# Kernel optimization log

Hardware: AMD Instinct MI355X
Metric: run time of the kernel (lower is better)

The kernel has to match this reference:

```python
"""Two-layer interleaved hybrid streaming-encoder trunk (chunk-causal, CHUNK = 64 frames).

Layer i uses token mixer (i mod 2):
  mixer 0: chunked spatial gating unit (gMLP style), 128-position blocks, 8 channel groups,
           each with its own block-causal 128x128 position-mixing matrix.
  mixer 1: multi-head latent attention (DeepSeek-V3 style) with low-rank q / kv latents and a
           decoupled rotary key shared by all heads; block-causal chunk mask, 128-query sweep.
Every layer is a Conformer macaron:
  x += 1/2 SwiGLU(RMSNorm(x)); x += mixer(RMSNorm(x)); x += 1/2 SwiGLU(RMSNorm(x))
and the trunk ends with one RMSNorm.

Inputs:  x (BATCH, SEQ, D_MODEL) float32, positions (BATCH, SEQ) int32 absolute stream positions.
Output:  (BATCH, SEQ, D_MODEL).
"""
import jax, jax.numpy as jnp
from jax import lax

D_MODEL = 2048
BATCH = 2
SEQ = 8192
DEPTH = 2

CHUNK = 64
N_MIXERS = 2
N_A_LAYERS = (DEPTH + 1) // 2
N_B_LAYERS = DEPTH // 2
EPS = 1e-6

D_FF = 5632

SGU_BLOCK = 128
SGU_WIDTH = 2 * D_MODEL
SGU_GROUPS = 8
SGU_GROUP_DIM = SGU_WIDTH // SGU_GROUPS

MLA_HEADS = 16
Q_LORA = 512
KV_LORA = 512
QK_NOPE = 128
QK_ROPE = 64
V_DIM = 128
QK_DIM = QK_NOPE + QK_ROPE
ROPE_THETA = 10000.0
Q_BLOCK = 128


def rmsnorm(x, g):
    xf = x.astype(jnp.float32)
    y = xf * lax.rsqrt(jnp.mean(xf * xf, axis=-1, keepdims=True) + EPS)
    return (y * g.astype(jnp.float32)).astype(x.dtype)


def layernorm(x, g, b):
    xf = x.astype(jnp.float32)
    mu = jnp.mean(xf, axis=-1, keepdims=True)
    var = jnp.mean(jnp.square(xf - mu), axis=-1, keepdims=True)
    y = (xf - mu) * lax.rsqrt(var + EPS)
    return (y * g.astype(jnp.float32) + b.astype(jnp.float32)).astype(x.dtype)


def swiglu(h, w_in, w_out):
    gate, up = jnp.split(h @ w_in, 2, axis=-1)
    return (jax.nn.silu(gate) * up) @ w_out


def rope(x, positions):
    half = x.shape[-1] // 2
    inv_freq = 1.0 / (ROPE_THETA ** (jnp.arange(half, dtype=jnp.float32) / half))
    ang = positions.astype(jnp.float32)[..., None] * inv_freq
    cos = jnp.cos(ang)[:, :, None, :]
    sin = jnp.sin(ang)[:, :, None, :]
    xf = x.astype(jnp.float32)
    x1, x2 = xf[..., :half], xf[..., half:]
    out = jnp.concatenate([x1 * cos - x2 * sin, x1 * sin + x2 * cos], axis=-1)
    return out.astype(x.dtype)


def sgu_mixer(h, w_in, v_gain, v_bias, w_spatial, b_spatial, w_out):
    B, S, _ = h.shape
    uv = jax.nn.gelu(h @ w_in)
    u, v = jnp.split(uv, 2, axis=-1)
    v = layernorm(v, v_gain, v_bias)
    nb = S // SGU_BLOCK
    v = v.reshape(B, nb, SGU_BLOCK, SGU_GROUPS, SGU_GROUP_DIM)
    pos_chunk = jnp.arange(SGU_BLOCK) // CHUNK
    mask = pos_chunk[:, None] >= pos_chunk[None, :]
    ws = jnp.where(mask[None], w_spatial, jnp.zeros_like(w_spatial))
    mixed = jnp.einsum('gij,bnjgc->bnigc', ws, v)
    mixed = mixed + b_spatial.T[None, None, :, :, None]
    gated = u * mixed.reshape(B, S, SGU_WIDTH)
    return gated @ w_out


def mla_mixer(h, positions, w_in, q_norm_g, w_q_up, kv_norm_g, w_kv_up, w_out):
    B, S, _ = h.shape
    proj = h @ w_in
    q_lat, kv_lat, k_rope = jnp.split(proj, [Q_LORA, Q_LORA + KV_LORA], axis=-1)
    q = (rmsnorm(q_lat, q_norm_g) @ w_q_up).reshape(B, S, MLA_HEADS, QK_DIM)
    q = jnp.concatenate([q[..., :QK_NOPE], rope(q[..., QK_NOPE:], positions)], axis=-1)
    q = q * (QK_DIM ** -0.5)
    k_rope = rope(k_rope[:, :, None, :], positions)
    kv = (rmsnorm(kv_lat, kv_norm_g) @ w_kv_up).reshape(B, S, MLA_HEADS, QK_NOPE + V_DIM)
    k_nope, v = kv[..., :QK_NOPE], kv[..., QK_NOPE:]
    k = jnp.concatenate(
        [k_nope, jnp.broadcast_to(k_rope, (B, S, MLA_HEADS, QK_ROPE))], axis=-1)

    nq = S // Q_BLOCK
    q_blocks = q.reshape(B, nq, Q_BLOCK, MLA_HEADS, QK_DIM).transpose(1, 0, 2, 3, 4)
    key_chunk = jnp.arange(S) // CHUNK

    def attend(args):
        qb, idx = args
        q_chunk = (idx * Q_BLOCK + jnp.arange(Q_BLOCK)) // CHUNK
        mask = key_chunk[None, :] <= q_chunk[:, None]
        s = jnp.einsum('bqhd,bkhd->bhqk', qb, k).astype(jnp.float32)
        s = jnp.where(mask[None, None], s, -jnp.inf)
        p = jax.nn.softmax(s, axis=-1).astype(v.dtype)
        return jnp.einsum('bhqk,bkhd->bqhd', p, v)

    o = lax.map(attend, (q_blocks, jnp.arange(nq)))
    o = o.transpose(1, 0, 2, 3, 4).reshape(B, S, MLA_HEADS * V_DIM)
    return o @ w_out


def setup_inputs(seed: int = 0) -> dict:
    key = jax.random.key(seed)
    ks = jax.random.split(key, 24)

    def nrm(k, shape, scale):
        return jax.random.normal(k, shape, jnp.float32) * scale

    def gain(k, shape):
        return 1.0 + 0.02 * jax.random.normal(k, shape, jnp.float32)

    x = jax.random.normal(ks[0], (BATCH, SEQ, D_MODEL), jnp.float32)
    offset = jax.random.randint(ks[1], (BATCH, 1), 0, 4096, dtype=jnp.int32)
    positions = offset + jnp.arange(SEQ, dtype=jnp.int32)[None, :]
    return {
        "x": x,
        "positions": positions,
        "ln_ffn1": gain(ks[2], (DEPTH, D_MODEL)),
        "ffn1_w_in": nrm(ks[3], (DEPTH, D_MODEL, 2 * D_FF), D_MODEL ** -0.5),
        "ffn1_w_out": nrm(ks[4], (DEPTH, D_FF, D_MODEL), D_FF ** -0.5),
        "ln_mix": gain(ks[5], (DEPTH, D_MODEL)),
        "ln_ffn2": gain(ks[6], (DEPTH, D_MODEL)),
        "ffn2_w_in": nrm(ks[7], (DEPTH, D_MODEL, 2 * D_FF), D_MODEL ** -0.5),
        "ffn2_w_out": nrm(ks[8], (DEPTH, D_FF, D_MODEL), D_FF ** -0.5),
        "sgu_w_in": nrm(ks[9], (N_A_LAYERS, D_MODEL, 2 * SGU_WIDTH), D_MODEL ** -0.5),
        "sgu_v_gain": gain(ks[10], (N_A_LAYERS, SGU_WIDTH)),
        "sgu_v_bias": nrm(ks[11], (N_A_LAYERS, SGU_WIDTH), 0.02),
        "sgu_w_spatial": nrm(ks[12], (N_A_LAYERS, SGU_GROUPS, SGU_BLOCK, SGU_BLOCK), SGU_BLOCK ** -0.5),
        "sgu_b_spatial": gain(ks[13], (N_A_LAYERS, SGU_GROUPS, SGU_BLOCK)),
        "sgu_w_out": nrm(ks[14], (N_A_LAYERS, SGU_WIDTH, D_MODEL), SGU_WIDTH ** -0.5),
        "mla_w_in": nrm(ks[15], (N_B_LAYERS, D_MODEL, Q_LORA + KV_LORA + QK_ROPE), D_MODEL ** -0.5),
        "mla_q_norm": gain(ks[16], (N_B_LAYERS, Q_LORA)),
        "mla_w_q_up": nrm(ks[17], (N_B_LAYERS, Q_LORA, MLA_HEADS * QK_DIM), Q_LORA ** -0.5),
        "mla_kv_norm": gain(ks[18], (N_B_LAYERS, KV_LORA)),
        "mla_w_kv_up": nrm(ks[19], (N_B_LAYERS, KV_LORA, MLA_HEADS * (QK_NOPE + V_DIM)), KV_LORA ** -0.5),
        "mla_w_out": nrm(ks[20], (N_B_LAYERS, MLA_HEADS * V_DIM, D_MODEL), (MLA_HEADS * V_DIM) ** -0.5),
        "ln_final": gain(ks[21], (D_MODEL,)),
    }


def reference(x, positions, ln_ffn1, ffn1_w_in, ffn1_w_out, ln_mix, ln_ffn2, ffn2_w_in, ffn2_w_out,
              sgu_w_in, sgu_v_gain, sgu_v_bias, sgu_w_spatial, sgu_b_spatial, sgu_w_out,
              mla_w_in, mla_q_norm, mla_w_q_up, mla_kv_norm, mla_w_kv_up, mla_w_out, ln_final):
    for i in range(DEPTH):
        x = x + 0.5 * swiglu(rmsnorm(x, ln_ffn1[i]), ffn1_w_in[i], ffn1_w_out[i])
        h = rmsnorm(x, ln_mix[i])
        j = i // N_MIXERS
        if i % N_MIXERS == 0:
            x = x + sgu_mixer(h, sgu_w_in[j], sgu_v_gain[j], sgu_v_bias[j],
                              sgu_w_spatial[j], sgu_b_spatial[j], sgu_w_out[j])
        else:
            x = x + mla_mixer(h, positions, mla_w_in[j], mla_q_norm[j], mla_w_q_up[j],
                              mla_kv_norm[j], mla_w_kv_up[j], mla_w_out[j])
        x = x + 0.5 * swiglu(rmsnorm(x, ln_ffn2[i]), ffn2_w_in[i], ffn2_w_out[i])
    return rmsnorm(x, ln_final)
```

## Files before the change

kernel.hip:

```cpp
#include <hip/hip_runtime.h>
#include <hip/hip_cooperative_groups.h>
#include <cstdio>
#include <cstdint>
namespace cg = cooperative_groups;
constexpr int NWAVES = 8, NTHR = 512;
constexpr int M = 16384, SEQ = 8192, DM = 2048, FF = 5632, SW = 4096;
constexpr int NH = 16, QKD = 192, MLA_IN = 1088, MLA_INP = 1280, QUP_N = 3072, KVUP_N = 4096;
constexpr float EPS = 1e-6f;
constexpr float C2 = 0.07216878364870322f * 1.4426950408889634f;

constexpr size_t MiB = 1u << 20;
constexpr size_t WS_ROPE = 1 * MiB;
constexpr size_t WS_RSS = 5 * MiB, RSS_SZ = 131072, WS_QSS = WS_RSS + 7 * RSS_SZ, WS_KVSS = WS_QSS + RSS_SZ, WS_VSUM = WS_KVSS + RSS_SZ, WS_VSQ = WS_VSUM + RSS_SZ, WS_STAT_END = WS_VSQ + RSS_SZ;
constexpr size_t WS_WFI = 8 * MiB, WFI_SZ = 44 * MiB, WS_WFO = 184 * MiB, WFO_SZ = 22 * MiB;
constexpr size_t WS_WSI = 272 * MiB, WS_WSO = 304 * MiB, WS_WMI = 320 * MiB, WS_WQU = 325 * MiB, WS_WKV = 328 * MiB, WS_WMO = 332 * MiB;
constexpr size_t WS_XN = 340 * MiB, WS_BIG = 404 * MiB, WS_PROJ = 660 * MiB, WS_O = 700 * MiB, WS_KR = 764 * MiB, WS_END = 766 * MiB;
constexpr int LDS_BYTES = 147456;

#define GAS __attribute__((address_space(1)))
#define KARG_U64(i) (((const volatile unsigned long long __attribute__((address_space(4)))*)__builtin_amdgcn_kernarg_segment_ptr())[(i)])
#define KARG_PTR(i) ((const void*)(const GAS void*)KARG_U64(i))
#define KARG_INT(i) (((const volatile int __attribute__((address_space(4)))*)__builtin_amdgcn_kernarg_segment_ptr())[48 + (i)])
#define IN_F(i) ((const float*)KARG_PTR(i))
#define OUT_P ((float*)KARG_PTR(22))
#define WS_P ((unsigned char*)KARG_PTR(23))
typedef unsigned long long u64_t;
__device__ __forceinline__ void stat_add(u64_t* p, float v) { atomicAdd(p, (u64_t)__float2ll_rn(v * 16777216.0f)); }
__device__ __forceinline__ float stat_get(u64_t v) { return (float)(long long)v * (1.0f / 16777216.0f); }
__device__ __forceinline__ float xrow_sum(float v) {
    { auto r = __builtin_amdgcn_permlane16_swap(__float_as_uint(v), __float_as_uint(v), false, false); v = __uint_as_float(r[0]) + __uint_as_float(r[1]); }
    { auto r = __builtin_amdgcn_permlane32_swap(__float_as_uint(v), __float_as_uint(v), false, false); v = __uint_as_float(r[0]) + __uint_as_float(r[1]); }
    return v;
}
namespace pg8 {
#define PG8_LAS __attribute__((address_space(3)))
typedef unsigned short bf16_t;
typedef short bf16x8 __attribute__((ext_vector_type(8)));
typedef float f32x4 __attribute__((ext_vector_type(4)));
typedef unsigned u32x4 __attribute__((ext_vector_type(4)));
typedef unsigned u32x2 __attribute__((ext_vector_type(2)));
constexpr int BM = 256, BK = 64, HALF = 128, HTB = HALF * BK * 2  , STAGE_BYTES = 8 * HTB, NXCD = 8, WGM = 8;

__host__ __device__ __forceinline__ int lds_byte(int r, int c) { const int st = (r >> 4) * 2 + (c >> 5), rr = r & 15, cc = c & 31, ob = rr * 64 + cc * 2; return st * 1024 + (ob ^ (((ob >> 9) & 1) << 5)); }
__host__ __device__ __forceinline__ void stage_rc(int b, int& R, int& C) { const int st = b / 1024, sb = b % 1024, swz = sb ^ (((sb >> 9) & 1) << 5); R = (st >> 1) * 16 + swz / 64; C = (st & 1) * 32 + (swz % 64) / 2; }
__host__ __device__ __forceinline__ int perm32(int rho) { const int n = rho >> 4, i = rho & 15; return 8 * (i >> 2) + 4 * n + (i & 3); }

struct Unit { int pm, pn; };
struct Gemm { const bf16_t* A; const bf16_t* Bt; int M, N, K, lda; };

struct StaticOrder {
    int nM, nN, nwg, G, c;
    __host__ __device__ void init(int M, int N, int G_, int c_) { nM = M / BM; nN = N / BM; nwg = nM * nN; G = G_; c = c_; }
    __host__ __device__ bool next(int i, Unit& u) const {
        const long L = (long)i * G + c; if (L >= nwg) return false;
        int wgid = (int)L; { const int q = nwg / NXCD, r = nwg % NXCD, xcd = wgid % NXCD, off = wgid / NXCD; wgid = (xcd < r ? xcd * (q + 1) : r * (q + 1) + (xcd - r) * q) + off; }
        const int nig = WGM * nN, gid = wgid / nig, fm = gid * WGM, gsz = (nM - fm) < WGM ? (nM - fm) : WGM;
        u.pm = fm + ((wgid % nig) % gsz); u.pn = (wgid % nig) / gsz; return true;
    }
    __device__ __forceinline__ void a_ready(const Unit&) const {}
    __device__ __forceinline__ void done(const Unit&) const {}
};

__device__ __forceinline__ unsigned cvt_pk_bf16(float lo, float hi) { unsigned r; asm volatile("v_cvt_pk_bf16_f32 %0, %1, %2" : "=v"(r) : "v"(lo), "v"(hi)); return r; }
typedef float f32x2 __attribute__((ext_vector_type(2)));
__device__ __forceinline__ float fast_sigmoid(float x) { return __builtin_amdgcn_rcpf(1.0f + __builtin_amdgcn_exp2f(-1.4426950408889634f * x)); }
__device__ __forceinline__ float gelu_tanh(float x) { const float k1 = -2.0f * 0.7978845608028654f * 1.4426950408889634f, k2 = k1 * 0.044715f;
    const float p = __builtin_fmaf(k2, x * x, k1); return x * __builtin_amdgcn_rcpf(1.0f + __builtin_amdgcn_exp2f(p * x)); }
__device__ __forceinline__ float silu_f(float x) { return x * fast_sigmoid(x); }

constexpr float RS_EPS = 1e-6f;
__device__ __forceinline__ float row_rstd(float ss, float inv_n) { return __builtin_amdgcn_rsqf(ss * inv_n + RS_EPS); }
__device__ __forceinline__ void rss_prefetch(PG8_LAS unsigned char* xl, const u64_t* rss, const Unit& u, int wr, int wid, int lane) {
#pragma unroll
    for (int j = 0; j < 4; ++j) __builtin_amdgcn_global_load_lds((const unsigned*)(rss + u.pm * BM + (j >> 1) * HALF + wr * 64) + (j & 1) * 64 + lane, (PG8_LAS unsigned*)(xl + wid * 1024 + j * 256), 4, 0, 0);
}
__device__ __forceinline__ void rss_wait() { asm volatile("s_waitcnt vmcnt(16)" ::: "memory"); }
__device__ __forceinline__ float rss_read(const PG8_LAS unsigned char* xl, int wid, int ai, int m, int fr) {
    const u32x2 w = *(const PG8_LAS u32x2*)(xl + wid * 1024 + ai * 512 + (m * 16 + fr) * 8); return __builtin_fmaf((float)w.y, 256.0f, (float)w.x * (1.0f / 16777216.0f)); }
template <int ACT  , int STAT> struct EpiBf16 {
    static constexpr bool PERM = true, AFTER_DRAIN = false;
    unsigned o_off; int ldc; int split_cols; unsigned split_stride;
    unsigned rss_off; float inv_n; unsigned st0_off, st1_off;
    __device__ __forceinline__ void prefetch(PG8_LAS unsigned char* xl, const Unit& u, int wr, int wid, int lane) const { rss_prefetch(xl, (const u64_t*)(WS_P + rss_off), u, wr, wid, lane); }
    __device__ __forceinline__ void operator()(const f32x4 (&acc)[2][2][4][2], const Unit& u, int wr, int wc, int fr, int fq, const PG8_LAS unsigned char* xl, int wid) const {
        rss_wait();
        unsigned char* ws_ = WS_P; u64_t* st0 = (u64_t*)(ws_ + st0_off); u64_t* st1 = (u64_t*)(ws_ + st1_off);
        const int row0 = u.pm * BM + wr * 64 + fr; int colt = u.pn * BM; bf16_t* base = (bf16_t*)(ws_ + o_off); int t = 0;
        if (split_cols) { t = colt / split_cols; base += (size_t)t * split_stride; colt -= t * split_cols; }
        const int col0 = colt + wc * 32 + 8 * fq;
        const bool do_stat = (STAT == 1) ? (t == 1) : (STAT == 2) ? (u.pn < 4) : false;
#pragma unroll
        for (int ai = 0; ai < 2; ++ai)
#pragma unroll
            for (int m = 0; m < 4; ++m) { const int row = row0 + ai * HALF + m * 16; bf16_t* rowp = base + (size_t)row * ldc + col0;
                const float rs = row_rstd(rss_read(xl, wid, ai, m, fr), inv_n); float s1 = 0.f, s2 = 0.f;
#pragma unroll
                for (int bj = 0; bj < 2; ++bj) { f32x4 v0 = acc[ai][bj][m][0] * rs, v1 = acc[ai][bj][m][1] * rs;
                    if (ACT == 1) {
                        const float k1 = -2.0f * 0.7978845608028654f * 1.4426950408889634f, k2 = k1 * 0.044715f;
                        f32x4 z0 = (v0 * v0 * k2 + k1) * v0, z1 = (v1 * v1 * k2 + k1) * v1;
#pragma unroll
                        for (int e = 0; e < 4; ++e) { z0[e] = __builtin_amdgcn_exp2f(z0[e]); z1[e] = __builtin_amdgcn_exp2f(z1[e]); }
                        z0 = z0 + 1.0f; z1 = z1 + 1.0f;
#pragma unroll
                        for (int e = 0; e < 4; ++e) { z0[e] = __builtin_amdgcn_rcpf(z0[e]); z1[e] = __builtin_amdgcn_rcpf(z1[e]); }
                        v0 = v0 * z0; v1 = v1 * z1; }
                    if (STAT != 0) { const f32x4 t1 = v0 + v1, t2 = v0 * v0 + v1 * v1; s1 += (t1[0] + t1[1]) + (t1[2] + t1[3]); s2 += (t2[0] + t2[1]) + (t2[2] + t2[3]); }
                    u32x4 w; w.x = cvt_pk_bf16(v0[0], v0[1]); w.y = cvt_pk_bf16(v0[2], v0[3]); w.z = cvt_pk_bf16(v1[0], v1[1]); w.w = cvt_pk_bf16(v1[2], v1[3]);
                    *(u32x4*)(rowp + bj * HALF) = w; }
                if (STAT != 0) { if (do_stat) {
                    s1 = xrow_sum(s1); s2 = xrow_sum(s2);
                    if (fq == 0) { if (STAT == 1) { stat_add(st0 + row, s1); stat_add(st1 + row, s2); } else stat_add((u.pn < 2 ? st0 : st1) + row, s2); } } } }
    }
};
struct EpiSwiglu {
    static constexpr bool PERM = true, AFTER_DRAIN = false;
    unsigned o_off; int ldc; unsigned rss_off; float inv_n;
    __device__ __forceinline__ void prefetch(PG8_LAS unsigned char* xl, const Unit& u, int wr, int wid, int lane) const { rss_prefetch(xl, (const u64_t*)(WS_P + rss_off), u, wr, wid, lane); }
    __device__ __forceinline__ void operator()(const f32x4 (&acc)[2][2][4][2], const Unit& u, int wr, int wc, int fr, int fq, const PG8_LAS unsigned char* xl, int wid) const {
        rss_wait();
        unsigned char* ws_ = WS_P; bf16_t* O = (bf16_t*)(ws_ + o_off);
        const int row0 = u.pm * BM + wr * 64 + fr; const int col0 = u.pn * HALF + wc * 32 + 8 * fq;
#pragma unroll
        for (int ai = 0; ai < 2; ++ai)
#pragma unroll
            for (int m = 0; m < 4; ++m) { const int row = row0 + ai * HALF + m * 16; bf16_t* rowp = O + (size_t)row * ldc + col0;
                const float rs = row_rstd(rss_read(xl, wid, ai, m, fr), inv_n);
                const float ce = -1.4426950408889634f * rs, rs2 = rs * rs;
                f32x4 g0 = acc[ai][0][m][0], g1 = acc[ai][0][m][1]; const f32x4 u0 = acc[ai][1][m][0], u1 = acc[ai][1][m][1];
                const f32x4 z0 = g0 * ce, z1 = g1 * ce; f32x4 d0, d1;
#pragma unroll
                for (int e = 0; e < 4; ++e) { d0[e] = __builtin_amdgcn_exp2f(z0[e]); d1[e] = __builtin_amdgcn_exp2f(z1[e]); }
                d0 = d0 + 1.0f; d1 = d1 + 1.0f;
#pragma unroll
                for (int e = 0; e < 4; ++e) { d0[e] = __builtin_amdgcn_rcpf(d0[e]); d1[e] = __builtin_amdgcn_rcpf(d1[e]); }
                g0 = (g0 * u0) * (d0 * rs2); g1 = (g1 * u1) * (d1 * rs2);
                u32x4 w; w.x = cvt_pk_bf16(g0[0], g0[1]); w.y = cvt_pk_bf16(g0[2], g0[3]); w.z = cvt_pk_bf16(g1[0], g1[1]); w.w = cvt_pk_bf16(g1[2], g1[3]);
                *(u32x4*)rowp = w; }
    }
};
struct EpiResid {
    static constexpr bool PERM = true, AFTER_DRAIN = false;
    int use_in; float scale; unsigned rss_off;
    __device__ __forceinline__ void prefetch(PG8_LAS unsigned char*, const Unit&, int, int, int) const {}
    __device__ __forceinline__ void operator()(const f32x4 (&acc)[2][2][4][2], const Unit& u, int wr, int wc, int fr, int fq, const PG8_LAS unsigned char*, int) const {
        unsigned char* ws_ = WS_P; const float* xin = IN_F(0); bf16_t* xn = (bf16_t*)(ws_ + WS_XN); u64_t* rss_out = (u64_t*)(ws_ + rss_off); constexpr int ldc = DM;
        const int col0 = u.pn * BM + wc * 32 + 8 * fq;
// ... 2 lines not shown
#pragma unroll
            for (int m = 0; m < 4; ++m) { const int row = u.pm * BM + ai * HALF + wr * 64 + m * 16 + fr; const size_t off = (size_t)row * ldc + col0;
                f32x4 bs[2][2];
                if (use_in) {
#pragma unroll
                    for (int bj = 0; bj < 2; ++bj)
#pragma unroll
                        for (int n = 0; n < 2; ++n) bs[bj][n] = *(const f32x4*)(xin + off + bj * HALF + n * 4);
                } else {
#pragma unroll
                    for (int bj = 0; bj < 2; ++bj) { const u32x4 w = *(const u32x4*)(xn + off + bj * HALF);
                        bs[bj][0] = (f32x4){__uint_as_float(w.x << 16), __uint_as_float(w.x & 0xffff0000u), __uint_as_float(w.y << 16), __uint_as_float(w.y & 0xffff0000u)};
                        bs[bj][1] = (f32x4){__uint_as_float(w.z << 16), __uint_as_float(w.z & 0xffff0000u), __uint_as_float(w.w << 16), __uint_as_float(w.w & 0xffff0000u)}; }
                }
                float s2 = 0.f;
#pragma unroll
                for (int bj = 0; bj < 2; ++bj) { const f32x4 v0 = bs[bj][0] + acc[ai][bj][m][0] * scale, v1 = bs[bj][1] + acc[ai][bj][m][1] * scale;
                    u32x4 w; w.x = cvt_pk_bf16(v0[0], v0[1]); w.y = cvt_pk_bf16(v0[2], v0[3]); w.z = cvt_pk_bf16(v1[0], v1[1]); w.w = cvt_pk_bf16(v1[2], v1[3]);
                    *(u32x4*)(xn + off + bj * HALF) = w;
                    { const f32x4 t2 = v0 * v0 + v1 * v1; s2 += (t2[0] + t2[1]) + (t2[2] + t2[3]); } }
                s2 = xrow_sum(s2);
                if (fq == 0) stat_add(rss_out + row, s2);
                if (m == 3) asm volatile("" ::: "memory"); }
    }
};
template <class Epi, class Sched, bool ALIGN_EPI = false, bool SP2 = false>
__device__ __forceinline__ void gemm_phase(PG8_LAS unsigned char* lds, const Gemm g, const Sched& S, const Epi& E) {
    int tid_ = threadIdx.x; asm volatile("" : "+v"(tid_));
    const int tid = tid_, wid = __builtin_amdgcn_readfirstlane(tid >> 6), lane = tid & 63, wr = wid >> 2, wc = wid & 3, fr = lane & 15, fq = lane >> 4;
    const int K = g.K, nt = K / BK;
    unsigned voffA[2], voffB[2];
#pragma unroll
    for (int i = 0; i < 2; ++i) { int R, C; stage_rc(tid * 16 + i * 8192, R, C); const int Rb = Epi::PERM ? ((R & ~31) + perm32(R & 31)) : R;
        voffA[i] = (unsigned)(R * g.lda + C) * 2u; voffB[i] = (unsigned)(Rb * K + C) * 2u; }
    const size_t kstep = (size_t)(BK * 2);
    const size_t hstep = (size_t)HALF * K * 2;
    const size_t tstep = 2 * hstep;
    const size_t hstepA = (size_t)HALF * g.lda * 2, tstepA = 2 * hstepA;
    const unsigned ldsw = (unsigned)wid * 1024u;
    const int aoff = lds_byte(wr * 64 + fr, fq * 8), boff = lds_byte(wc * 32 + fr, fq * 8);
#define PG8_SA(b, h) (((b) * 2 + (h)) * HTB)
#define PG8_SB(b, h) ((4 + (b) * 2 + (h)) * HTB)
#define PG8_STAGE(bufoff, gbase, voff) do { _Pragma("unroll") for (int _i = 0; _i < 2; ++_i) \
        __builtin_amdgcn_global_load_lds((const unsigned*)((const char*)(gbase) + (voff)[_i]), (PG8_LAS unsigned*)(lds + (bufoff) + ldsw + _i * 8192), 16, 0, 0); } while (0)
#define PG8_LDA(dst, b, h) do { _Pragma("unroll") for (int m = 0; m < 4; ++m) _Pragma("unroll") for (int k = 0; k < 2; ++k) dst[m][k] = *(const PG8_LAS bf16x8*)(lds + PG8_SA(b, h) + aoff + m * 2048 + k * 1024); } while (0)
#define PG8_LDB(dst, b, h) do { _Pragma("unroll") for (int n = 0; n < 2; ++n) _Pragma("unroll") for (int k = 0; k < 2; ++k) dst[n][k] = *(const PG8_LAS bf16x8*)(lds + PG8_SB(b, h) + boff + n * 2048 + k * 1024); } while (0)
#define PG8_MMA(ai, bj, At, Bt) do { __builtin_amdgcn_s_setprio(1); _Pragma("unroll") for (int m = 0; m < 4; ++m) _Pragma("unroll") for (int n = 0; n < 2; ++n) _Pragma("unroll") for (int k = 0; k < 2; ++k) \
        acc[ai][bj][m][n] = __builtin_amdgcn_mfma_f32_16x16x32_bf16(Bt[n][k], At[m][k], acc[ai][bj][m][n], 0, 0, 0); __builtin_amdgcn_s_setprio(0); } while (0)
#define PG8_WAIT_V(n) asm volatile("s_waitcnt vmcnt(" #n ")" ::: "memory")
#define PG8_WAIT_L(n) asm volatile("s_waitcnt lgkmcnt(" #n ")" ::: "memory")
#define PG8_BAR __builtin_amdgcn_s_barrier()
#define PG8_SCHED __builtin_amdgcn_sched_barrier(0)
    Unit cur, nxt; int ui = 0;
    if (!S.next(0, cur)) return;
    f32x4 acc[2][2][4][2];
#pragma unroll
    for (int a = 0; a < 2; ++a)
#pragma unroll
        for (int b = 0; b < 2; ++b)
#pragma unroll
            for (int m = 0; m < 4; ++m)
#pragma unroll
                for (int n = 0; n < 2; ++n) acc[a][b][m][n] = (f32x4){0.f, 0.f, 0.f, 0.f};
    bf16x8 At[4][2], B0[2][2], B1[2][2];
    const char* cA = (const char*)g.A + (size_t)cur.pm * tstepA; const char* cB = (const char*)g.Bt + (size_t)cur.pn * tstep;
    S.a_ready(cur);
    if constexpr (SP2) {
        PG8_STAGE(PG8_SB(0, 0), cB, voffB); PG8_STAGE(PG8_SB(0, 1), cB + hstep, voffB); PG8_STAGE(PG8_SA(0, 0), cA, voffA); PG8_STAGE(PG8_SA(0, 1), cA + hstepA, voffA);
        if (wr == 1) PG8_BAR;
        PG8_WAIT_V(2); PG8_BAR;
        PG8_STAGE(PG8_SB(1, 0), cB + kstep, voffB); PG8_STAGE(PG8_SA(1, 0), cA + kstep, voffA); PG8_STAGE(PG8_SB(1, 1), cB + hstep + kstep, voffB);
        PG8_WAIT_V(6); PG8_BAR;
    } else {
        PG8_STAGE(PG8_SB(0, 0), cB, voffB); PG8_STAGE(PG8_SA(0, 0), cA, voffA); PG8_STAGE(PG8_SB(0, 1), cB + hstep, voffB); PG8_STAGE(PG8_SA(0, 1), cA + hstepA, voffA);
        if (wr == 1) PG8_BAR;
        PG8_WAIT_V(4); PG8_BAR;
        PG8_STAGE(PG8_SB(1, 0), cB + kstep, voffB); PG8_STAGE(PG8_SA(1, 0), cA + kstep, voffA); PG8_STAGE(PG8_SB(1, 1), cB + hstep + kstep, voffB);
        PG8_WAIT_V(6); PG8_BAR;
    }
    for (;;) {
        const bool has_next = S.next(ui + 1, nxt);
        const char* nA = has_next ? (const char*)g.A + (size_t)nxt.pm * tstepA : cA; const char* nB = has_next ? (const char*)g.Bt + (size_t)nxt.pn * tstep : cB;
        for (int t = 0; t < nt; t += 2) {
            const bool last = (t == nt - 2);
            const char* a1 = cA + (size_t)(t + 1) * kstep;
            const char* a2 = last ? nA : cA + (size_t)(t + 2) * kstep; const char* b2 = last ? nB : cB + (size_t)(t + 2) * kstep;
            const char* a3 = a2 + kstep; const char* b3 = b2 + kstep;
            if (last && has_next) S.a_ready(nxt);
            if (last) E.prefetch(lds + STAGE_BYTES, cur, wr, wid, lane);
            if constexpr (SP2) {
            PG8_LDB(B0, 0, 0); PG8_LDB(B1, 0, 1); PG8_SCHED; PG8_LDA(At, 0, 0); PG8_STAGE(PG8_SA(1, 1), a1 + hstepA, voffA);
            PG8_WAIT_V(8); PG8_WAIT_L(0); PG8_BAR; PG8_MMA(0, 0, At, B0); PG8_MMA(0, 1, At, B1); PG8_BAR; PG8_SCHED;
            PG8_LDA(At, 0, 1); PG8_STAGE(PG8_SB(0, 0), b2, voffB); PG8_STAGE(PG8_SB(0, 1), b2 + hstep, voffB); PG8_STAGE(PG8_SA(0, 0), a2, voffA);
            PG8_WAIT_V(8); PG8_WAIT_L(0); PG8_BAR; PG8_MMA(1, 0, At, B0); PG8_MMA(1, 1, At, B1); PG8_BAR; PG8_SCHED;
            PG8_LDB(B0, 1, 0); PG8_LDB(B1, 1, 1); PG8_SCHED; PG8_LDA(At, 1, 0); PG8_STAGE(PG8_SA(0, 1), a2 + hstepA, voffA);
            PG8_WAIT_V(8); PG8_WAIT_L(0); PG8_BAR; PG8_MMA(0, 0, At, B0); PG8_MMA(0, 1, At, B1); PG8_BAR; PG8_SCHED;
            PG8_LDA(At, 1, 1); PG8_STAGE(PG8_SB(1, 0), b3, voffB); PG8_STAGE(PG8_SB(1, 1), b3 + hstep, voffB); PG8_STAGE(PG8_SA(1, 0), a3, voffA);
            PG8_WAIT_V(8); PG8_WAIT_L(0); PG8_BAR; PG8_MMA(1, 0, At, B0); PG8_MMA(1, 1, At, B1); PG8_BAR; PG8_SCHED;
            } else {
            PG8_LDB(B0, 0, 0); PG8_SCHED; PG8_LDA(At, 0, 0); PG8_STAGE(PG8_SA(1, 1), a1 + hstepA, voffA);
            PG8_WAIT_L(8); PG8_BAR; PG8_WAIT_L(0); PG8_MMA(0, 0, At, B0); PG8_BAR; PG8_SCHED;
            PG8_LDB(B1, 0, 1); PG8_STAGE(PG8_SB(0, 0), b2, voffB);
            PG8_BAR; PG8_WAIT_L(0); PG8_MMA(0, 1, At, B1); PG8_BAR;
            PG8_LDA(At, 0, 1); PG8_STAGE(PG8_SA(0, 0), a2, voffA);
            PG8_BAR; PG8_WAIT_L(0); PG8_MMA(1, 0, At, B0); PG8_BAR; PG8_SCHED;
            PG8_STAGE(PG8_SB(0, 1), b2 + hstep, voffB);
            PG8_WAIT_V(6); PG8_BAR; PG8_MMA(1, 1, At, B1); PG8_BAR;
            PG8_LDB(B0, 1, 0); PG8_SCHED; PG8_LDA(At, 1, 0); PG8_STAGE(PG8_SA(0, 1), a2 + hstepA, voffA);
            PG8_WAIT_L(8); PG8_BAR; PG8_WAIT_L(0); PG8_MMA(0, 0, At, B0); PG8_BAR; PG8_SCHED;
            PG8_LDB(B1, 1, 1); PG8_STAGE(PG8_SB(1, 0), b3, voffB);
            PG8_BAR; PG8_WAIT_L(0); PG8_MMA(0, 1, At, B1); PG8_BAR;
            PG8_LDA(At, 1, 1); PG8_STAGE(PG8_SA(1, 0), a3, voffA);
            PG8_BAR; PG8_WAIT_L(0); PG8_MMA(1, 0, At, B0); PG8_BAR; PG8_SCHED;
            PG8_STAGE(PG8_SB(1, 1), b3 + hstep, voffB);
            PG8_WAIT_V(6); PG8_BAR; PG8_MMA(1, 1, At, B1); PG8_BAR;
// ... 23 lines not shown
#undef PG8_LDA
#undef PG8_LDB
#undef PG8_MMA
#undef PG8_WAIT_V
#undef PG8_WAIT_L
#undef PG8_BAR
#undef PG8_SCHED
}
}

#ifndef MK_PER_PHASE
#define MK_PER_PHASE 0
#endif
#define LAS __attribute__((address_space(3)))
typedef unsigned short bf16;
typedef unsigned v4u __attribute__((ext_vector_type(4)));
typedef unsigned v2u __attribute__((ext_vector_type(2)));
typedef float f32x4 __attribute__((ext_vector_type(4)));
typedef float f32x2v __attribute__((ext_vector_type(2)));
typedef short bf16x8 __attribute__((ext_vector_type(8)));
typedef short s16x4 __attribute__((ext_vector_type(4)));
typedef float f32x16 __attribute__((ext_vector_type(16)));

__device__ __forceinline__ float wave_sum(float v) {
#pragma unroll
    for (int o = 1; o < 64; o <<= 1) v += __shfl_xor(v, o);
    return v;
}
__device__ __forceinline__ unsigned pk2(float lo, float hi) { return pg8::cvt_pk_bf16(lo, hi); }
__device__ __forceinline__ float bflo(unsigned w) { return __uint_as_float(w << 16); }
__device__ __forceinline__ float bfhi(unsigned w) { return __uint_as_float(w & 0xffff0000u); }

__device__ __forceinline__ void transpose_item(const float* W, int K, int N, bf16* WT, int mode, float scale, const float* kgain, LAS float* scr, int item, int lane) {
    const int nblk = N / 64, kb = item / nblk, nb = item % nblk, k0 = 64 * kb, n0 = 64 * nb;
    int drow0 = n0;
    if (mode == 1) { const int half = (n0 >= FF) ? 1 : 0; const int j = n0 - half * FF; drow0 = (j >> 7) * 256 + half * 128 + (j & 127); }
    f32x2v v[32];
    const float* src = W + (size_t)(k0 + (lane >> 5)) * N + n0 + 2 * (lane & 31);
#pragma unroll
    for (int i = 0; i < 32; ++i) v[i] = __builtin_nontemporal_load((const f32x2v*)(src + (size_t)(2 * i) * N));
#pragma unroll
    for (int i = 0; i < 32; ++i) { LAS float* d = scr + (2 * i + (lane >> 5)) * 65 + 2 * (lane & 31); d[0] = v[i].x; d[1] = v[i].y; }
    asm volatile("s_waitcnt lgkmcnt(0)" ::: "memory");
    const int c = lane & 7;
    f32x4 g0 = (f32x4){scale, scale, scale, scale}, g1 = g0;
    if (kgain) { g0 = *(const f32x4*)(kgain + k0 + 8 * c) * scale; g1 = *(const f32x4*)(kgain + k0 + 8 * c + 4) * scale; }
#pragma unroll
    for (int j = 0; j < 8; ++j) { const int n = (lane >> 3) + 8 * j; const LAS float* s = scr + (8 * c) * 65 + n;
        v4u o; o.x = pk2(s[0 * 65] * g0.x, s[1 * 65] * g0.y); o.y = pk2(s[2 * 65] * g0.z, s[3 * 65] * g0.w); o.z = pk2(s[4 * 65] * g1.x, s[5 * 65] * g1.y); o.w = pk2(s[6 * 65] * g1.z, s[7 * 65] * g1.w);
        *(v4u*)(WT + (size_t)(drow0 + n) * K + k0 + 8 * c) = o; }
    asm volatile("s_waitcnt lgkmcnt(0)" ::: "memory");
}
__device__ __forceinline__ void transpose_matrix(const float* W, int K, int N, bf16* WT, int mode, float scale, const float* kgain, LAS float* scr, int gw, int NGW, int lane) {
    const int items = (K / 64) * (N / 64);
    for (int it = gw; it < items; it += NGW) transpose_item(W, K, N, WT, mode, scale, kgain, scr, it, lane);
}

__device__ __forceinline__ void row_bf16_ss(const float* xrow, bf16* orow, u64_t* ss_out, int lane) {
    const f32x4* xr = (const f32x4*)xrow + lane;
    f32x4 v[8]; float s = 0.f;
#pragma unroll
    for (int j = 0; j < 8; ++j) { v[j] = xr[64 * j]; s += (v[j].x * v[j].x + v[j].y * v[j].y) + (v[j].z * v[j].z + v[j].w * v[j].w); }
    s = wave_sum(s);
    v2u* o8 = (v2u*)orow + lane;
#pragma unroll
    for (int j = 0; j < 8; ++j) { v2u o; o.x = pk2(v[j].x, v[j].y); o.y = pk2(v[j].z, v[j].w); o8[64 * j] = o; }
    if (lane == 0) *ss_out = (u64_t)__float2ll_rn(s * 16777216.0f);
}
__device__ __forceinline__ void rms_row_out(const bf16* xrow, const float* g, float ss, float* orow, int lane) {
    const float rstd = 1.0f / sqrtf(ss * (1.f / DM) + EPS);
    const v4u* xr = (const v4u*)xrow + lane; const f32x4* gr = (const f32x4*)g + 2 * lane; f32x4* o = (f32x4*)orow + 2 * lane;
    v4u w[4];
#pragma unroll
    for (int j = 0; j < 4; ++j) w[j] = xr[64 * j];
#pragma unroll
    for (int j = 0; j < 4; ++j) { const f32x4 g0 = gr[128 * j], g1 = gr[128 * j + 1];
        o[128 * j] = (f32x4){bflo(w[j].x) * rstd * g0.x, bfhi(w[j].x) * rstd * g0.y, bflo(w[j].y) * rstd * g0.z, bfhi(w[j].y) * rstd * g0.w};
        o[128 * j + 1] = (f32x4){bflo(w[j].z) * rstd * g1.x, bfhi(w[j].z) * rstd * g1.y, bflo(w[j].w) * rstd * g1.z, bfhi(w[j].w) * rstd * g1.w}; }
}

__device__ __forceinline__ void sgu_spatial_phase(LAS unsigned char* lds, const bf16* U, bf16* GO, const bf16* V, const u64_t* vsum, const u64_t* vsq, const float* gain, const float* bias, const float* wsp, const float* bsp, int G, int bx) {
    constexpr int P = 272, VTB = 128 * P;
    LAS unsigned char* WsL = lds; LAS float* GB = (LAS float*)(lds + 3 * VTB);
    int tid_ = threadIdx.x; asm volatile("" : "+v"(tid_));
    const int tid = tid_, lane = tid & 63, fr = lane & 15, fq = lane >> 4; const int wid = __builtin_amdgcn_readfirstlane(tid >> 6);
    const int cc = tid & 15, jp = tid >> 4;
    const int nunits = bx < 1024 ? (1024 - bx + G - 1) / G : 0, nch = 4 * nunits;
// ... 253 lines not shown
        }
    }
    __syncthreads();
}

struct Args { const void* in[22]; float* out; unsigned char* ws; int ph_lo, ph_hi, coop, pad; };
constexpr int NPHASES = 17;

__global__ void __launch_bounds__(NTHR, 2) mk_fwd(Args a) {
    extern __shared__ __attribute__((aligned(16))) unsigned char lds_raw[];
    LAS unsigned char* lds = (LAS unsigned char*)lds_raw;
    cg::grid_group grid = cg::this_grid();
    const int G = gridDim.x;
#define NGW (G * NWAVES)
    const int ph_lo = KARG_INT(0), ph_hi = KARG_INT(1), coop = KARG_INT(2);
    int ph = 0;
#ifndef DUP_MASK
#define DUP_MASK 0u
#endif
    volatile LAS unsigned* bar_st = (volatile LAS unsigned*)(lds + 147456 - 64);
    if (threadIdx.x < 2) bar_st[threadIdx.x] = 0u;
    __syncthreads();
    XcdBarrier xbar; xbar.bar = (unsigned*)WS_P; xbar.x = 0; xbar.st = bar_st;
    bool bar_ready = false;
#define BEGIN_PHASE if (ph_lo <= ph && ph < ph_hi) { for (int rep_ = 0; rep_ < ((((unsigned)DUP_MASK >> ph) & 1u) ? 2 : 1); ++rep_) { unsigned char* ws = WS_P; float* out = OUT_P; bf16* XN = (bf16*)(ws + WS_XN); bf16* BIG = (bf16*)(ws + WS_BIG); f32x2v* TAB = (f32x2v*)(ws + WS_ROPE); int tid_ = threadIdx.x, bx_ = blockIdx.x; asm volatile("" : "+v"(tid_), "+s"(bx_)); const int tid = tid_, bx = bx_, lane = tid & 63, wave = __builtin_amdgcn_readfirstlane(tid >> 6), gw = bx * NWAVES + wave; (void)bx; (void)out; (void)XN; (void)BIG; (void)TAB; (void)lane; (void)tid; (void)wave; (void)gw;
#define END_PHASE } if (coop && ph + 1 < ph_hi) { if (!bar_ready) { grid.sync(); xbar = xcd_barrier_post((unsigned*)WS_P, bar_st); bar_ready = true; } else { xbar.bar = (unsigned*)WS_P; xcd_barrier(xbar); } } } ++ph;

    BEGIN_PHASE
        if (bx == 0) for (int i = tid; i < XCD_BAR_WORDS; i += NTHR) ((unsigned*)ws)[i] = 0u;
        { v4u* z = (v4u*)(ws + WS_RSS + RSS_SZ); const int nz = (int)((WS_STAT_END - WS_RSS - RSS_SZ) / 16);
          for (int i = bx * NTHR + tid; i < nz; i += G * NTHR) z[i] = (v4u){0u, 0u, 0u, 0u}; }
        { const float* x_in = IN_F(0); u64_t* rss0 = (u64_t*)(ws + WS_RSS);
          for (int m = gw; m < M; m += NGW) row_bf16_ss(x_in + (size_t)m * DM, XN + (size_t)m * DM, rss0 + m, lane); }
        LAS float* scr = (LAS float*)(lds + wave * 16640);
        for (int i = 0; i < 2; ++i) for (int w = 0; w < 2; ++w) {
            transpose_matrix((w ? IN_F(7) : IN_F(3)) + (size_t)i * DM * 2 * FF, DM, 2 * FF, (bf16*)(ws + WS_WFI + (size_t)(2 * i + w) * WFI_SZ), 1, 1.f, (w ? IN_F(6) : IN_F(2)) + i * DM, scr, gw, NGW, lane);
            transpose_matrix((w ? IN_F(8) : IN_F(4)) + (size_t)i * FF * DM, FF, DM, (bf16*)(ws + WS_WFO + (size_t)(2 * i + w) * WFO_SZ), 0, 1.f, nullptr, scr, gw, NGW, lane);
        }
        transpose_matrix(IN_F(9), DM, 2 * SW, (bf16*)(ws + WS_WSI), 0, 1.f, IN_F(5), scr, gw, NGW, lane);
        transpose_matrix(IN_F(14), SW, DM, (bf16*)(ws + WS_WSO), 0, 1.f, nullptr, scr, gw, NGW, lane);
        transpose_matrix(IN_F(15), DM, MLA_IN, (bf16*)(ws + WS_WMI), 0, 1.f, IN_F(5) + DM, scr, gw, NGW, lane);
        transpose_matrix(IN_F(17), 512, QUP_N, (bf16*)(ws + WS_WQU), 0, C2, IN_F(16), scr, gw, NGW, lane);
        transpose_matrix(IN_F(19), 512, KVUP_N, (bf16*)(ws + WS_WKV), 0, 1.f, IN_F(18), scr, gw, NGW, lane);
        transpose_matrix(IN_F(20), DM, DM, (bf16*)(ws + WS_WMO), 0, 1.f, nullptr, scr, gw, NGW, lane);
        { v4u* padp = (v4u*)(ws + WS_WMI + (size_t)MLA_IN * DM * 2); const int npad = (MLA_INP - MLA_IN) * DM * 2 / 16;
          for (int i = bx * NTHR + tid; i < npad; i += G * NTHR) padp[i] = (v4u){0u, 0u, 0u, 0u}; }
        for (int idx = bx * NTHR + tid; idx < M * 32; idx += G * NTHR) { const int m = idx >> 5, f = idx & 31;
            const float inv = __builtin_amdgcn_exp2f(-(float)f * (13.287712379549449f / 32.f)); const float ang = (float)((const int*)KARG_PTR(1))[m] * inv;
            double rev = (double)ang * 0.15915494309189535; rev -= __builtin_rint(rev); const float fr = (float)rev;
            TAB[idx] = (f32x2v){__builtin_amdgcn_cosf(fr), __builtin_amdgcn_sinf(fr)}; }
    END_PHASE

#pragma nounroll
    for (int f = 0; f < 4; ++f) {
        const int layer = f >> 1;
        const int ni = f + (f > 0 ? 1 : 0) + (f > 2 ? 1 : 0);
        BEGIN_PHASE
            pg8::Gemm gm{XN, (const bf16*)(ws + WS_WFI + (size_t)f * WFI_SZ), M, 2 * FF, DM, DM}; pg8::StaticOrder S; S.init(M, 2 * FF, G, bx);
            pg8::EpiSwiglu E{(unsigned)WS_BIG, FF, (unsigned)(WS_RSS + (size_t)ni * RSS_SZ), 1.f / DM};
#ifndef DIS_G0
            pg8::gemm_phase<pg8::EpiSwiglu, pg8::StaticOrder, true, true>(lds, gm, S, E);
#endif
        END_PHASE
        BEGIN_PHASE
            pg8::Gemm gm{BIG, (const bf16*)(ws + WS_WFO + (size_t)f * WFO_SZ), M, DM, FF, FF}; pg8::StaticOrder S; S.init(M, DM, G, bx);
            pg8::EpiResid E{f == 0 ? 1 : 0, 0.5f, (unsigned)(WS_RSS + (size_t)(ni + 1) * RSS_SZ)};
#ifndef DIS_G1
            pg8::gemm_phase<pg8::EpiResid, pg8::StaticOrder, true, true>(lds, gm, S, E);
#endif
        END_PHASE
        if ((f & 1) == 0) {
            const int mi = 1 + 3 * layer;
            if (layer == 0) {
                BEGIN_PHASE
                    pg8::Gemm gm{XN, (const bf16*)(ws + WS_WSI), M, 2 * SW, DM, DM}; pg8::StaticOrder S; S.init(M, 2 * SW, G, bx);
                    pg8::EpiBf16<1, 1> E{(unsigned)WS_BIG, SW, SW, (unsigned)((size_t)M * SW), (unsigned)(WS_RSS + (size_t)mi * RSS_SZ), 1.f / DM, (unsigned)WS_VSUM, (unsigned)WS_VSQ};
#ifndef DIS_G2
                    pg8::gemm_phase<pg8::EpiBf16<1, 1>, pg8::StaticOrder, true, true>(lds, gm, S, E);
#endif
                END_PHASE
                BEGIN_PHASE
#ifndef DIS_SGU
                    sgu_spatial_phase(lds, BIG, BIG + (size_t)M * SW, BIG + (size_t)M * SW, (const u64_t*)(ws + WS_VSUM), (const u64_t*)(ws + WS_VSQ), IN_F(10), IN_F(11), IN_F(12), IN_F(13), G, bx);
#endif
                END_PHASE
            } else {
#define PROJ ((bf16*)(ws + WS_PROJ))
#define KR ((bf16*)(ws + WS_KR))
#define Qb BIG
#define KVb (BIG + (size_t)M * QUP_N)
#define Ob ((bf16*)(ws + WS_O))
                BEGIN_PHASE
                    pg8::Gemm gm{XN, (const bf16*)(ws + WS_WMI), M, MLA_INP, DM, DM}; pg8::StaticOrder S; S.init(M, MLA_INP, G, bx);
                    pg8::EpiBf16<0, 2> E{(unsigned)WS_PROJ, MLA_INP, 0, 0u, (unsigned)(WS_RSS + (size_t)mi * RSS_SZ), 1.f / DM, (unsigned)WS_QSS, (unsigned)WS_KVSS};
#ifndef DIS_G3
                    pg8::gemm_phase<pg8::EpiBf16<0, 2>, pg8::StaticOrder, true, true>(lds, gm, S, E);
#endif
                END_PHASE
                BEGIN_PHASE
                    for (int m = gw; m < M; m += NGW) if (lane < 32) { const bf16* prow = PROJ + (size_t)m * MLA_INP;
                        const float x1 = __uint_as_float((unsigned)prow[1024 + lane] << 16), x2 = __uint_as_float((unsigned)prow[1056 + lane] << 16);
                        const f32x2v cs = TAB[(size_t)m * 32 + lane]; const unsigned w = pk2(x1 * cs.x - x2 * cs.y, x1 * cs.y + x2 * cs.x);
                        KR[(size_t)m * 64 + lane] = (bf16)(w & 0xffffu); KR[(size_t)m * 64 + 32 + lane] = (bf16)(w >> 16); }
                    { pg8::Gemm gm{PROJ, (const bf16*)(ws + WS_WQU), M, QUP_N, 512, MLA_INP}; pg8::StaticOrder S; S.init(M, QUP_N, G, bx);
                      pg8::EpiBf16<0, 0> E{(unsigned)WS_BIG, QUP_N, 0, 0u, (unsigned)WS_QSS, 1.f / 512, 0u, 0u};
#ifndef DIS_G4
                      pg8::gemm_phase<pg8::EpiBf16<0, 0>, pg8::StaticOrder, true, true>(lds, gm, S, E);
#endif
                    }
                    { pg8::Gemm gm{PROJ + 512, (const bf16*)(ws + WS_WKV), M, KVUP_N, 512, MLA_INP}; pg8::StaticOrder S; S.init(M, KVUP_N, G, bx);
                      pg8::EpiBf16<0, 0> E{(unsigned)(WS_BIG + (size_t)M * QUP_N * 2), KVUP_N, 0, 0u, (unsigned)WS_KVSS, 1.f / 512, 0u, 0u};
#ifndef DIS_G5
                      pg8::gemm_phase<pg8::EpiBf16<0, 0>, pg8::StaticOrder, true, true>(lds, gm, S, E);
#endif
                    }
                END_PHASE
                BEGIN_PHASE
#ifndef DIS_ATTN
                    attn_phase(lds, Qb, KVb, KR, TAB, Ob, G, bx);
#endif
                END_PHASE
            }
            BEGIN_PHASE
                pg8::Gemm gm{layer ? Ob : BIG + (size_t)M * SW, (const bf16*)(ws + (layer ? WS_WMO : WS_WSO)), M, DM, layer ? DM : SW, layer ? DM : SW}; pg8::StaticOrder S; S.init(M, DM, G, bx);
                pg8::EpiResid E{0, 1.0f, (unsigned)(WS_RSS + (size_t)(mi + 1) * RSS_SZ)};
#ifndef DIS_G6
                pg8::gemm_phase<pg8::EpiResid, pg8::StaticOrder, true, true>(lds, gm, S, E);
#endif
            END_PHASE
        }
    }
    BEGIN_PHASE
        const float* g = IN_F(21); const u64_t* rss = (const u64_t*)(ws + WS_RSS + 6 * RSS_SZ);
        for (int m = gw; m < M; m += NGW) rms_row_out(XN + (size_t)m * DM, g, stat_get(rss[m]), out + (size_t)m * DM, lane);
// ... 31 lines not shown
```

Measured before the change: 6.057 ms.

## Split MLA rope-key projection into split-K partial GEMM and halve transpose tiles

The MLA input projection previously ran as a padded 1280-wide GEMM, where the last 256-wide tile carried only 64 useful rope-key columns. Now the main GEMM covers 1024 columns, and the rope-key 64 columns are computed by a separate split-K GEMM over four 512-deep K slices. Each slice writes fp32 partials that the rope phase sums and scales by the row rstd. Separately, the weight-transpose helper now uses 64x32 tiles instead of 64x64, which reduces LDS scratch and register use per item. The split-K GEMM still computes full 256-wide tiles and discards most of each, and it adds fp32 partial traffic.

```diff
diff --git a/kernel.hip b/kernel.hip
--- a/kernel.hip
+++ b/kernel.hip
@@ -46,7 +46,7 @@
 __host__ __device__ __forceinline__ int perm32(int rho) { const int n = rho >> 4, i = rho & 15; return 8 * (i >> 2) + 4 * n + (i & 3); }
 
 struct Unit { int pm, pn; };
-struct Gemm { const bf16_t* A; const bf16_t* Bt; int M, N, K, lda; };
+struct Gemm { const bf16_t* A; const bf16_t* Bt; int M, N, K, lda; int ldb; unsigned a_pn_step, b_pn_step; };
 
 struct StaticOrder {
     int nM, nN, nwg, G, c;
@@ -113,6 +113,18 @@
                     if (fq == 0) { if (STAT == 1) { stat_add(st0 + row, s1); stat_add(st1 + row, s2); } else stat_add((u.pn < 2 ? st0 : st1) + row, s2); } } } }
     }
 };
+struct EpiPartial {
+    static constexpr bool PERM = true, AFTER_DRAIN = false;
+    unsigned o_off;
+    __device__ __forceinline__ void prefetch(PG8_LAS unsigned char*, const Unit&, int, int, int) const {}
+    __device__ __forceinline__ void operator()(const f32x4 (&acc)[2][2][4][2], const Unit& u, int wr, int wc, int fr, int fq, const PG8_LAS unsigned char*, int) const {
+        if (wc < 2) { float* P = (float*)(WS_P + o_off) + (size_t)u.pn * M * 64 + wc * 32 + 8 * fq;
+#pragma unroll
+            for (int ai = 0; ai < 2; ++ai)
+#pragma unroll
+                for (int m = 0; m < 4; ++m) { float* p = P + (size_t)(u.pm * BM + ai * HALF + wr * 64 + m * 16 + fr) * 64; *(f32x4*)p = acc[ai][0][m][0]; *(f32x4*)(p + 4) = acc[ai][0][m][1]; } }
+    }
+};
 struct EpiSwiglu {
     static constexpr bool PERM = true, AFTER_DRAIN = false;
     unsigned o_off; int ldc; unsigned rss_off; float inv_n;
@@ -181,11 +193,11 @@
     unsigned voffA[2], voffB[2];
 #pragma unroll
     for (int i = 0; i < 2; ++i) { int R, C; stage_rc(tid * 16 + i * 8192, R, C); const int Rb = Epi::PERM ? ((R & ~31) + perm32(R & 31)) : R;
-        voffA[i] = (unsigned)(R * g.lda + C) * 2u; voffB[i] = (unsigned)(Rb * K + C) * 2u; }
+        voffA[i] = (unsigned)(R * g.lda + C) * 2u; voffB[i] = (unsigned)(Rb * (g.ldb ? g.ldb : K) + C) * 2u; }
     const size_t kstep = (size_t)(BK * 2);
-    const size_t hstep = (size_t)HALF * K * 2;
+    const size_t hstep = (size_t)HALF * (g.ldb ? g.ldb : K) * 2;
     const size_t tstep = 2 * hstep;
-    const size_t hstepA = (size_t)HALF * g.lda * 2, tstepA = 2 * hstepA;
+    const size_t hstepA = (size_t)HALF * g.lda * 2, tstepA = 2 * hstepA; const size_t bstep = g.b_pn_step ? (size_t)g.b_pn_step : tstep, astep = (size_t)g.a_pn_step;
     const unsigned ldsw = (unsigned)wid * 1024u;
     const int aoff = lds_byte(wr * 64 + fr, fq * 8), boff = lds_byte(wc * 32 + fr, fq * 8);
 #define PG8_SA(b, h) (((b) * 2 + (h)) * HTB)
@@ -212,7 +224,7 @@
 #pragma unroll
                 for (int n = 0; n < 2; ++n) acc[a][b][m][n] = (f32x4){0.f, 0.f, 0.f, 0.f};
     bf16x8 At[4][2], B0[2][2], B1[2][2];
-    const char* cA = (const char*)g.A + (size_t)cur.pm * tstepA; const char* cB = (const char*)g.Bt + (size_t)cur.pn * tstep;
+    const char* cA = (const char*)g.A + (size_t)cur.pm * tstepA + (size_t)cur.pn * astep; const char* cB = (const char*)g.Bt + (size_t)cur.pn * bstep;
     S.a_ready(cur);
     if constexpr (SP2) {
         PG8_STAGE(PG8_SB(0, 0), cB, voffB); PG8_STAGE(PG8_SB(0, 1), cB + hstep, voffB); PG8_STAGE(PG8_SA(0, 0), cA, voffA); PG8_STAGE(PG8_SA(0, 1), cA + hstepA, voffA);
@@ -229,7 +241,7 @@
     }
     for (;;) {
         const bool has_next = S.next(ui + 1, nxt);
-        const char* nA = has_next ? (const char*)g.A + (size_t)nxt.pm * tstepA : cA; const char* nB = has_next ? (const char*)g.Bt + (size_t)nxt.pn * tstep : cB;
+        const char* nA = has_next ? (const char*)g.A + (size_t)nxt.pm * tstepA + (size_t)nxt.pn * astep : cA; const char* nB = has_next ? (const char*)g.Bt + (size_t)nxt.pn * bstep : cB;
         for (int t = 0; t < nt; t += 2) {
             const bool last = (t == nt - 2);
             const char* a1 = cA + (size_t)(t + 1) * kstep;
@@ -319,27 +331,27 @@
 __device__ __forceinline__ float bfhi(unsigned w) { return __uint_as_float(w & 0xffff0000u); }
 
 __device__ __forceinline__ void transpose_item(const float* W, int K, int N, bf16* WT, int mode, float scale, const float* kgain, LAS float* scr, int item, int lane) {
-    const int nblk = N / 64, kb = item / nblk, nb = item % nblk, k0 = 64 * kb, n0 = 64 * nb;
+    const int nblk = N / 32, kb = item / nblk, nb = item % nblk, k0 = 64 * kb, n0 = 32 * nb;
     int drow0 = n0;
     if (mode == 1) { const int half = (n0 >= FF) ? 1 : 0; const int j = n0 - half * FF; drow0 = (j >> 7) * 256 + half * 128 + (j & 127); }
-    f32x2v v[32];
-    const float* src = W + (size_t)(k0 + (lane >> 5)) * N + n0 + 2 * (lane & 31);
-#pragma unroll
-    for (int i = 0; i < 32; ++i) v[i] = __builtin_nontemporal_load((const f32x2v*)(src + (size_t)(2 * i) * N));
-#pragma unroll
-    for (int i = 0; i < 32; ++i) { LAS float* d = scr + (2 * i + (lane >> 5)) * 65 + 2 * (lane & 31); d[0] = v[i].x; d[1] = v[i].y; }
+    float v[32];
+    const float* src = W + (size_t)(k0 + (lane >> 5)) * N + n0 + (lane & 31);
+#pragma unroll
+    for (int i = 0; i < 32; ++i) v[i] = __builtin_nontemporal_load(src + (size_t)(2 * i) * N);
+#pragma unroll
+    for (int i = 0; i < 32; ++i) scr[(2 * i + (lane >> 5)) * 33 + (lane & 31)] = v[i];
     asm volatile("s_waitcnt lgkmcnt(0)" ::: "memory");
     const int c = lane & 7;
     f32x4 g0 = (f32x4){scale, scale, scale, scale}, g1 = g0;
     if (kgain) { g0 = *(const f32x4*)(kgain + k0 + 8 * c) * scale; g1 = *(const f32x4*)(kgain + k0 + 8 * c + 4) * scale; }
 #pragma unroll
-    for (int j = 0; j < 8; ++j) { const int n = (lane >> 3) + 8 * j; const LAS float* s = scr + (8 * c) * 65 + n;
-        v4u o; o.x = pk2(s[0 * 65] * g0.x, s[1 * 65] * g0.y); o.y = pk2(s[2 * 65] * g0.z, s[3 * 65] * g0.w); o.z = pk2(s[4 * 65] * g1.x, s[5 * 65] * g1.y); o.w = pk2(s[6 * 65] * g1.z, s[7 * 65] * g1.w);
+    for (int j = 0; j < 4; ++j) { const int n = (lane >> 3) + 8 * j; const LAS float* s = scr + (8 * c) * 33 + n;
+        v4u o; o.x = pk2(s[0 * 33] * g0.x, s[1 * 33] * g0.y); o.y = pk2(s[2 * 33] * g0.z, s[3 * 33] * g0.w); o.z = pk2(s[4 * 33] * g1.x, s[5 * 33] * g1.y); o.w = pk2(s[6 * 33] * g1.z, s[7 * 33] * g1.w);
         *(v4u*)(WT + (size_t)(drow0 + n) * K + k0 + 8 * c) = o; }
     asm volatile("s_waitcnt lgkmcnt(0)" ::: "memory");
 }
 __device__ __forceinline__ void transpose_matrix(const float* W, int K, int N, bf16* WT, int mode, float scale, const float* kgain, LAS float* scr, int gw, int NGW, int lane) {
-    const int items = (K / 64) * (N / 64);
+    const int items = (K / 64) * (N / 32);
     for (int it = gw; it < items; it += NGW) transpose_item(W, K, N, WT, mode, scale, kgain, scr, it, lane);
 }
 
@@ -659,7 +671,7 @@
           for (int i = bx * NTHR + tid; i < nz; i += G * NTHR) z[i] = (v4u){0u, 0u, 0u, 0u}; }
         { const float* x_in = IN_F(0); u64_t* rss0 = (u64_t*)(ws + WS_RSS);
           for (int m = gw; m < M; m += NGW) row_bf16_ss(x_in + (size_t)m * DM, XN + (size_t)m * DM, rss0 + m, lane); }
-        LAS float* scr = (LAS float*)(lds + wave * 16640);
+        LAS float* scr = (LAS float*)(lds + wave * 16384);
         for (int i = 0; i < 2; ++i) for (int w = 0; w < 2; ++w) {
             transpose_matrix((w ? IN_F(7) : IN_F(3)) + (size_t)i * DM * 2 * FF, DM, 2 * FF, (bf16*)(ws + WS_WFI + (size_t)(2 * i + w) * WFI_SZ), 1, 1.f, (w ? IN_F(6) : IN_F(2)) + i * DM, scr, gw, NGW, lane);
             transpose_matrix((w ? IN_F(8) : IN_F(4)) + (size_t)i * FF * DM, FF, DM, (bf16*)(ws + WS_WFO + (size_t)(2 * i + w) * WFO_SZ), 0, 1.f, nullptr, scr, gw, NGW, lane);
@@ -718,15 +730,20 @@
 #define KVb (BIG + (size_t)M * QUP_N)
 #define Ob ((bf16*)(ws + WS_O))
                 BEGIN_PHASE
-                    pg8::Gemm gm{XN, (const bf16*)(ws + WS_WMI), M, MLA_INP, DM, DM}; pg8::StaticOrder S; S.init(M, MLA_INP, G, bx);
+                    pg8::Gemm gm{XN, (const bf16*)(ws + WS_WMI), M, 1024, DM, DM}; pg8::StaticOrder S; S.init(M, 1024, G, bx);
                     pg8::EpiBf16<0, 2> E{(unsigned)WS_PROJ, MLA_INP, 0, 0u, (unsigned)(WS_RSS + (size_t)mi * RSS_SZ), 1.f / DM, (unsigned)WS_QSS, (unsigned)WS_KVSS};
 #ifndef DIS_G3
                     pg8::gemm_phase<pg8::EpiBf16<0, 2>, pg8::StaticOrder, true, true>(lds, gm, S, E);
 #endif
+                    { pg8::Gemm gs{XN, (const bf16*)(ws + WS_WMI) + (size_t)1024 * DM, M, 1024, 512, DM, DM, 1024u, 1024u}; pg8::StaticOrder S2; S2.init(M, 1024, G, bx);
+                      pg8::EpiPartial E2{(unsigned)WS_O};
+                      pg8::gemm_phase<pg8::EpiPartial, pg8::StaticOrder, true, true>(lds, gs, S2, E2); }
                 END_PHASE
                 BEGIN_PHASE
-                    for (int m = gw; m < M; m += NGW) if (lane < 32) { const bf16* prow = PROJ + (size_t)m * MLA_INP;
-                        const float x1 = __uint_as_float((unsigned)prow[1024 + lane] << 16), x2 = __uint_as_float((unsigned)prow[1056 + lane] << 16);
+                    for (int m = gw; m < M; m += NGW) if (lane < 32) { const float* part = (const float*)(ws + WS_O) + (size_t)m * 64;
+                        const float rs = __builtin_amdgcn_rsqf(stat_get(((const u64_t*)(ws + WS_RSS + (size_t)mi * RSS_SZ))[m]) * (1.f / DM) + EPS);
+                        const float x1 = ((part[lane] + part[(size_t)M * 64 + lane]) + (part[(size_t)2 * M * 64 + lane] + part[(size_t)3 * M * 64 + lane])) * rs;
+                        const float x2 = ((part[32 + lane] + part[(size_t)M * 64 + 32 + lane]) + (part[(size_t)2 * M * 64 + 32 + lane] + part[(size_t)3 * M * 64 + 32 + lane])) * rs;
                         const f32x2v cs = TAB[(size_t)m * 32 + lane]; const unsigned w = pk2(x1 * cs.x - x2 * cs.y, x1 * cs.y + x2 * cs.x);
                         KR[(size_t)m * 64 + lane] = (bf16)(w & 0xffffu); KR[(size_t)m * 64 + 32 + lane] = (bf16)(w >> 16); }
                     { pg8::Gemm gm{PROJ, (const bf16*)(ws + WS_WQU), M, QUP_N, 512, MLA_INP}; pg8::StaticOrder S; S.init(M, QUP_N, G, bx);
```

After: 6.050 ms. No clear change (-0.1%).
